# Kernel tuning notes

Measured on AMD Instinct MI355X. Metric: run time of the kernel, lower is better.

## Reference

```python
import math
import jax, jax.numpy as jnp
from jax import lax
import numpy as np

D_MODEL = 2048
BATCH = 2
SEQ = 8192
DEPTH = 4

MIX_WIDTH = D_MODEL
N_MIXERS = 4
GROUP_WIDTH = MIX_WIDTH // N_MIXERS
HEAD_DIM = 128
N_HEADS = GROUP_WIDTH // HEAD_DIM
LRU_BLOCKS = 8
LRU_BLOCK_DIM = GROUP_WIDTH // LRU_BLOCKS
LRU_C = 8.0
SHORT_CONV = 4
FFN_CONV = 3
D_FF = ((8 * D_MODEL // 3 + 255) // 256) * 256
FOX_BLOCK = 128
GDN_CHUNK = 64
DILATED_PAIRS = ((128, 1), (512, 4), (2048, 16))
EPS = 1e-6
NEG_INF = -1e30

IN_SIZES = (GROUP_WIDTH, GROUP_WIDTH,
            3 * GROUP_WIDTH, N_HEADS,
            3 * GROUP_WIDTH, GROUP_WIDTH, N_HEADS, N_HEADS,
            3 * GROUP_WIDTH)
IN_COLS = sum(IN_SIZES)


def rmsnorm(x, gain):
    xf = x.astype(jnp.float32)
    y = xf * lax.rsqrt(jnp.mean(xf * xf, axis=-1, keepdims=True) + EPS)
    return (y * gain).astype(x.dtype)


def group_rmsnorm(y, gain, group):
    B, T, W = y.shape
    yg = y.astype(jnp.float32).reshape(B, T, W // group, group)
    yg = yg * lax.rsqrt(jnp.mean(yg * yg, axis=-1, keepdims=True) + EPS)
    return yg.reshape(B, T, W) * gain


def causal_dwconv(x, w, b=None):
    K = w.shape[0]
    T = x.shape[1]
    xp = jnp.pad(x, ((0, 0), (K - 1, 0), (0, 0)))
    y = sum(xp[:, k:k + T, :] * w[k] for k in range(K))
    return y if b is None else y + b


def split_cols(z, sizes):
    idx = np.cumsum(sizes)[:-1].tolist()
    return jnp.split(z, idx, axis=-1)


def to_heads(z):
    B, T, W = z.shape
    return z.reshape(B, T, W // HEAD_DIM, HEAD_DIM).transpose(0, 2, 1, 3)


def from_heads(z):
    B, H, T, d = z.shape
    return z.transpose(0, 2, 1, 3).reshape(B, T, H * d)


def l2norm(t):
    return t * lax.rsqrt(jnp.sum(t * t, axis=-1, keepdims=True) + EPS)


def rg_lru(xa, conv_w, conv_b, wa, ba, wx, bx, lam):
    B, T, W = xa.shape
    xc = causal_dwconv(xa, conv_w, conv_b).astype(jnp.float32)
    xb = xc.reshape(B, T, LRU_BLOCKS, LRU_BLOCK_DIM)
    r = jax.nn.sigmoid(jnp.einsum('btnc,ncd->btnd', xb, wa).reshape(B, T, W) + ba)
    i = jax.nn.sigmoid(jnp.einsum('btnc,ncd->btnd', xb, wx).reshape(B, T, W) + bx)
    log_a = -LRU_C * r * jax.nn.softplus(-lam)
    a = jnp.exp(log_a)
    u = jnp.sqrt(-jnp.expm1(2.0 * log_a)) * (i * xc)

    def combine(left, right):
        a_l, h_l = left
        a_r, h_r = right
        return a_l * a_r, a_r * h_l + h_r

    _, h = lax.associative_scan(combine, (a, u), axis=1)
    return h


def forgetting_attention(q, k, v, log_f):
    B, H, T, hd = q.shape
    nb = T // FOX_BLOCK
    c = jnp.cumsum(log_f, axis=-1)
    q = q * hd ** -0.5
    qb = jnp.moveaxis(q.reshape(B, H, nb, FOX_BLOCK, hd), 2, 0)
    cb = jnp.moveaxis(c.reshape(B, H, nb, FOX_BLOCK), 2, 0)
    starts = jnp.arange(nb) * FOX_BLOCK
    kpos = jnp.arange(T)

    def block(args):
        q_blk, c_blk, start = args
        s = jnp.einsum('bhqd,bhkd->bhqk', q_blk, k).astype(jnp.float32)
        s = s + c_blk[..., :, None] - c[..., None, :]
        qpos = start + jnp.arange(FOX_BLOCK)
        s = jnp.where(kpos[None, :] <= qpos[:, None], s, NEG_INF)
        p = jax.nn.softmax(s, axis=-1)
        return jnp.einsum('bhqk,bhkd->bhqd', p.astype(v.dtype), v)

    o = lax.map(block, (qb, cb, starts))
    return jnp.moveaxis(o, 0, 2).reshape(B, H, T, hd)


def gated_delta_rule(q, k, v, g, beta):
    B, H, T, dk = q.shape
    dv = v.shape[-1]
    C = GDN_CHUNK
    N = T // C
    q = q * dk ** -0.5
    qc = q.reshape(B, H, N, C, dk)
    kc = k.reshape(B, H, N, C, dk)
    vc = v.reshape(B, H, N, C, dv)
    bc = beta.reshape(B, H, N, C)
    gc = jnp.cumsum(g.reshape(B, H, N, C), axis=-1)
    tril = jnp.tril(jnp.ones((C, C), bool))
    strict = jnp.tril(jnp.ones((C, C), bool), -1)
    diff = gc[..., :, None] - gc[..., None, :]
    decay = jnp.where(tril, jnp.exp(jnp.where(tril, diff, 0.0)), 0.0)
    kbeta = kc * bc[..., None]
    vbeta = vc * bc[..., None]
    kk = jnp.einsum('bhnid,bhnjd->bhnij', kbeta, kc) * decay
    a_mat = jnp.where(strict, kk, 0.0) + jnp.eye(C, dtype=jnp.float32)
    rhs = jnp.concatenate([vbeta, kbeta * jnp.exp(gc)[..., None]], axis=-1)
    sol = lax.linalg.triangular_solve(a_mat, rhs, left_side=True, lower=True, unit_diagonal=True)
    u, w = sol[..., :dv], sol[..., dv:]
    qk = jnp.where(tril, jnp.einsum('bhnid,bhnjd->bhnij', qc, kc) * decay, 0.0)
    xs = tuple(jnp.moveaxis(t, 2, 0) for t in (qc, kc, u, w, qk, gc))

    def step(S, inp):
        q_i, k_i, u_i, w_i, qk_i, g_i = inp
        v_new = u_i - jnp.einsum('bhcd,bhde->bhce', w_i, S)
        o_inter = jnp.einsum('bhcd,bhde->bhce', q_i * jnp.exp(g_i)[..., None], S)
        o = o_inter + jnp.einsum('bhij,bhje->bhie', qk_i, v_new)
        g_last = g_i[..., -1:]
        S = S * jnp.exp(g_last)[..., None] + jnp.einsum(
            'bhcd,bhce->bhde', k_i * jnp.exp(g_last - g_i)[..., None], v_new)
        return S, o

    S0 = jnp.zeros((B, H, dk, dv), jnp.float32)
    _, o = lax.scan(step, S0, xs)
    return jnp.moveaxis(o, 0, 2).reshape(B, H, T, dv)


def gated_deltanet(qkv, z, beta_logit, alpha_logit, conv_w, a_log, dt_bias, norm_g):
    qkv = jax.nn.silu(causal_dwconv(qkv, conv_w)).astype(jnp.float32)
    q, k, v = [to_heads(t) for t in jnp.split(qkv, 3, axis=-1)]
    q, k = l2norm(q), l2norm(k)
    beta = jax.nn.sigmoid(beta_logit.astype(jnp.float32)).transpose(0, 2, 1)
    g = (-jnp.exp(a_log) * jax.nn.softplus(alpha_logit.astype(jnp.float32) + dt_bias)).transpose(0, 2, 1)
    o = gated_delta_rule(q, k, v, g, beta)
    o = o * lax.rsqrt(jnp.mean(o * o, axis=-1, keepdims=True) + EPS) * norm_g
    o = o * jax.nn.silu(to_heads(z).astype(jnp.float32))
    return from_heads(o)


def window_attention_lse(q, k, v, span):
    *lead, L, hd = q.shape
    nl = len(lead)
    n = -(-L // span)
    padw = [(0, 0)] * nl + [(0, n * span - L), (0, 0)]

    def blocks(t):
        return jnp.pad(t, padw).reshape(*lead, n, span, hd)

    def with_prev(t):
        prev = jnp.pad(t, [(0, 0)] * nl + [(1, 0), (0, 0), (0, 0)])[..., :-1, :, :]
        return jnp.concatenate([prev, t], axis=-2)

    qb = blocks(q * hd ** -0.5)
    kk = with_prev(blocks(k))
    vv = with_prev(blocks(v))
    s = jnp.einsum('...nqd,...nkd->...nqk', qb, kk).astype(jnp.float32)
    i = jnp.arange(span)[:, None]
    j = jnp.arange(2 * span)[None, :]
    dist = i + span - j
    key_pos = jnp.arange(n)[:, None, None] * span - span + j
    mask = (dist >= 0) & (dist <= span) & (key_pos >= 0)
    s = jnp.where(mask, s, NEG_INF)
    m = jnp.max(s, axis=-1, keepdims=True)
    p = jnp.exp(s - m)
    den = jnp.sum(p, axis=-1, keepdims=True)
    out = jnp.einsum('...nqk,...nkd->...nqd', p.astype(v.dtype), vv) / den.astype(v.dtype)
    lse = (m + jnp.log(den))[..., 0]
    out = out.reshape(*lead, n * span, hd)[..., :L, :]
    lse = lse.reshape(*lead, n * span)[..., :L]
    return out, lse


def dilated_branch(q, k, v, window, dil):
    B, H, T, hd = q.shape
    Td = T // dil

    def to_res(t):
        return t.reshape(B, H, Td, dil, hd).swapaxes(2, 3)

    o, lse = window_attention_lse(to_res(q), to_res(k), to_res(v), window // dil)
    return o.swapaxes(2, 3).reshape(B, H, T, hd), lse.swapaxes(2, 3).reshape(B, H, T)


def dilated_attention(q, k, v):
    outs, lses = [], []
    for window, dil in DILATED_PAIRS:
        o, lse = dilated_branch(q, k, v, window, dil)
        outs.append(o)
        lses.append(lse)
    wts = jax.nn.softmax(jnp.stack(lses), axis=0)
    return jnp.einsum('gbht,gbhtd->bhtd', wts.astype(q.dtype), jnp.stack(outs))


def conv_ffn(h, w_up, conv_w, conv_b, w_down):
    u = causal_dwconv(h @ w_up, conv_w, conv_b)
    up, gate = jnp.split(u, 2, axis=-1)
    return (jax.nn.silu(gate) * up) @ w_down


def setup_inputs(seed: int = 0) -> dict:
    key = jax.random.key(seed)
    ks = iter(jax.random.split(key, 32))
    f32 = jnp.float32

    def nrm(shape, scale):
        return scale * jax.random.normal(next(ks), shape, f32)

    def gain(shape):
        return 1.0 + 0.02 * jax.random.normal(next(ks), shape, f32)

    res_scale = (2 * DEPTH) ** -0.5
    x = jax.random.normal(next(ks), (BATCH, SEQ, D_MODEL), f32)
    norm_mix = gain((DEPTH, D_MODEL))
    w_in = nrm((DEPTH, D_MODEL, IN_COLS), D_MODEL ** -0.5)
    lru_conv_w = nrm((DEPTH, SHORT_CONV, GROUP_WIDTH), SHORT_CONV ** -0.5)
    lru_conv_b = nrm((DEPTH, GROUP_WIDTH), 0.01)
    lru_wa = nrm((DEPTH, LRU_BLOCKS, LRU_BLOCK_DIM, LRU_BLOCK_DIM), LRU_BLOCK_DIM ** -0.5)
    lru_ba = nrm((DEPTH, GROUP_WIDTH), 0.01)
    lru_wx = nrm((DEPTH, LRU_BLOCKS, LRU_BLOCK_DIM, LRU_BLOCK_DIM), LRU_BLOCK_DIM ** -0.5)
    lru_bx = nrm((DEPTH, GROUP_WIDTH), 0.01)
    a_c = jax.random.uniform(next(ks), (DEPTH, GROUP_WIDTH), f32, 0.9, 0.999)
    a_base = a_c ** (1.0 / LRU_C)
    lru_lambda = jnp.log(a_base) - jnp.log1p(-a_base)
    fox_f_bias = 3.0 + nrm((DEPTH, N_HEADS), 0.5)
    gdn_conv_w = nrm((DEPTH, SHORT_CONV, 3 * GROUP_WIDTH), SHORT_CONV ** -0.5)
    gdn_a_log = jnp.log(jax.random.uniform(next(ks), (DEPTH, N_HEADS), f32, 1.0, 16.0))
    dt = jnp.exp(jax.random.uniform(next(ks), (DEPTH, N_HEADS), f32, math.log(1e-3), math.log(1e-1)))
    gdn_dt_bias = dt + jnp.log(-jnp.expm1(-dt))
    gdn_norm = gain((DEPTH, HEAD_DIM))
    norm_a = gain((DEPTH, GROUP_WIDTH))
    norm_b = gain((DEPTH, GROUP_WIDTH))
    norm_d = gain((DEPTH, GROUP_WIDTH))
    w_out = nrm((DEPTH, MIX_WIDTH, D_MODEL), MIX_WIDTH ** -0.5 * res_scale)
    norm_ffn = gain((DEPTH, D_MODEL))
    ffn_w_up = nrm((DEPTH, D_MODEL, 2 * D_FF), D_MODEL ** -0.5)
    ffn_conv_w = nrm((DEPTH, FFN_CONV, 2 * D_FF), FFN_CONV ** -0.5)
    ffn_conv_b = nrm((DEPTH, 2 * D_FF), 0.01)
    ffn_w_down = nrm((DEPTH, D_FF, D_MODEL), D_FF ** -0.5 * res_scale)
    norm_final = gain((D_MODEL,))
    return {"x": x, "norm_mix": norm_mix, "w_in": w_in,
            "lru_conv_w": lru_conv_w, "lru_conv_b": lru_conv_b,
            "lru_wa": lru_wa, "lru_ba": lru_ba, "lru_wx": lru_wx, "lru_bx": lru_bx,
            "lru_lambda": lru_lambda, "fox_f_bias": fox_f_bias,
            "gdn_conv_w": gdn_conv_w, "gdn_a_log": gdn_a_log, "gdn_dt_bias": gdn_dt_bias,
            "gdn_norm": gdn_norm, "norm_a": norm_a, "norm_b": norm_b, "norm_d": norm_d,
            "w_out": w_out, "norm_ffn": norm_ffn, "ffn_w_up": ffn_w_up,
            "ffn_conv_w": ffn_conv_w, "ffn_conv_b": ffn_conv_b, "ffn_w_down": ffn_w_down,
            "norm_final": norm_final}

# ... rest of the reference not shown
```

## Files before the change

### kernel.hip

```cpp
#include <hip/hip_runtime.h>
#include <hip/hip_cooperative_groups.h>
#include <cstdio>
#include <cstdint>
namespace cg = cooperative_groups;
namespace pg8 {
#define PG8_LAS __attribute__((address_space(3)))
typedef unsigned short bf16_t;
typedef short bf16x8 __attribute__((ext_vector_type(8)));
typedef float f32x4 __attribute__((ext_vector_type(4)));
typedef unsigned u32x4 __attribute__((ext_vector_type(4)));
constexpr int BM = 256, BK = 64, HALF = 128, HTB = HALF * BK * 2  , STAGE_BYTES = 8 * HTB, NXCD = 8, WGM = 8;

__host__ __device__ __forceinline__ int lds_byte(int r, int c) { const int st = (r >> 4) * 2 + (c >> 5), rr = r & 15, cc = c & 31, ob = rr * 64 + cc * 2; return st * 1024 + (ob ^ (((ob >> 9) & 1) << 5)); }
__host__ __device__ __forceinline__ void stage_rc(int b, int& R, int& C) { const int st = b / 1024, sb = b % 1024, swz = sb ^ (((sb >> 9) & 1) << 5); R = (st >> 1) * 16 + swz / 64; C = (st & 1) * 32 + (swz % 64) / 2; }
__host__ __device__ __forceinline__ int perm32(int rho) { const int n = rho >> 4, i = rho & 15; return 8 * (i >> 2) + 4 * n + (i & 3); }

struct Unit { int pm, pn; };
struct Gemm { const bf16_t* A; const bf16_t* Bt; int M, N, K; };

struct StaticOrder {
    int nM, nN, nwg, G, c;
    __host__ __device__ void init(int M, int N, int G_, int c_) { nM = M / BM; nN = N / BM; nwg = nM * nN; G = G_; c = c_; }
    __host__ __device__ bool next(int i, Unit& u) const {
        const long L = (long)i * G + c; if (L >= nwg) return false;
// ... 157 lines not shown
#undef PG8_WAIT_V
#undef PG8_WAIT_L
#undef PG8_BAR
#undef PG8_SCHED
}
}

#define LAS __attribute__((address_space(3)))
typedef unsigned short bf16_t;
typedef short bf16x8 __attribute__((ext_vector_type(8)));
typedef short s16x4 __attribute__((ext_vector_type(4)));
typedef float f32x4 __attribute__((ext_vector_type(4)));
typedef float f32x16 __attribute__((ext_vector_type(16)));
typedef unsigned u32x4 __attribute__((ext_vector_type(4)));
typedef unsigned u32x2 __attribute__((ext_vector_type(2)));

constexpr int NB = 2, T = 8192, M = NB * T, DM = 2048, NZ = 6144, DFF = 5632, NFF2 = 11264, DEPTH = 4;
constexpr int WIN_COLS = 6156;
constexpr int ZC_AX = 0, ZC_AG = 512, ZC_BQ = 1024, ZC_BK = 1536, ZC_BV = 2048, ZC_CQ = 2560, ZC_CZ = 4096, ZC_DQ = 4608, ZC_DK = 5120, ZC_DV = 5632;
constexpr float EPS = 1e-6f;
constexpr int NTHR = 512;

constexpr size_t MiB = 1u << 20;
constexpr size_t WS_CTL = 0, WS_WIN = 1 * MiB, WS_WOUT = 97 * MiB, WS_WUP = 129 * MiB, WS_WDN = 305 * MiB, WS_WG = 393 * MiB, WS_HB = 394 * MiB, WS_ACT = 458 * MiB;
constexpr size_t WS_Z = 634 * MiB, WS_Y = 826 * MiB, WS_GL = 890 * MiB, WS_FOXC = 891 * MiB, WS_LRUA = 892 * MiB, WS_LRUU = 924 * MiB, WS_LAGG = 956 * MiB;
constexpr size_t WS_GREC = 957 * MiB, WS_GU = 1013 * MiB, WS_GLAST = 1045 * MiB, WS_OC = 1046 * MiB, WS_OD = 1078 * MiB, WS_LSE = 1126 * MiB, WS_END = 1127 * MiB;
constexpr size_t WS_U = 634 * MiB;
constexpr int GREC_BYTES = 57344;

constexpr int LDS_BYTES = 147456;
constexpr int LDS_MISC = 140 * 1024;

__device__ __forceinline__ unsigned f2bf(float f) { unsigned u = __builtin_bit_cast(unsigned, f); return (u + 0x7fffu + ((u >> 16) & 1u)) >> 16; }
__device__ __forceinline__ unsigned pk2(float lo, float hi) { return f2bf(lo) | (f2bf(hi) << 16); }
__device__ __forceinline__ float bf2f(unsigned short u) { return __builtin_bit_cast(float, (unsigned)u << 16); }
__device__ __forceinline__ float bflo(unsigned w) { return __builtin_bit_cast(float, w << 16); }
__device__ __forceinline__ float bfhi(unsigned w) { return __builtin_bit_cast(float, w & 0xffff0000u); }
__device__ __forceinline__ float wave_sum(float v) {
#pragma unroll
    for (int o = 1; o < 64; o <<= 1) v += __shfl_xor(v, o);
    return v;
}
__device__ __forceinline__ float sigmoidf_(float x) { return 1.0f / (1.0f + __expf(-x)); }
__device__ __forceinline__ float siluf_(float x) { return x / (1.0f + __expf(-x)); }
__device__ __forceinline__ float softplusf_(float x) { return fmaxf(x, 0.f) + log1pf(__expf(-fabsf(x))); }
__device__ __forceinline__ float gelu_tanh(float x) { const float u = 0.7978845608028654f * (x + 0.044715f * x * x * x); return 0.5f * x * (1.0f + tanhf(u)); }
__device__ __forceinline__ int perm32(int p) { const int g = p >> 3, j = p & 7; return (j < 4) ? (4 * g + j) : (16 + 4 * g + (j - 4)); }
__device__ __forceinline__ int invperm32(int x) { return (x < 16) ? (8 * (x >> 2) + (x & 3)) : (8 * ((x - 16) >> 2) + 4 + (x & 3)); }

struct Params {
    const float* in[25];
    float* out;
    unsigned char* ws;
};
struct Ctx {
    const LAS unsigned* tab;
    __device__ __forceinline__ unsigned long long ld(int i) const {
        const LAS unsigned* t = tab; asm volatile("" : "+v"(t));
        const unsigned lo = __builtin_amdgcn_readfirstlane(t[2 * i]), hi = __builtin_amdgcn_readfirstlane(t[2 * i + 1]);
        return ((unsigned long long)hi << 32) | lo;
    }
    __device__ __forceinline__ const float* in(int i) const { return (const float*)ld(i); }
    __device__ __forceinline__ float* out() const { return (float*)ld(25); }
    __device__ __forceinline__ unsigned char* ws() const { return (unsigned char*)ld(26); }
};

__device__ __forceinline__ void p0_item(const float* W, int ldw, int ncol0, bf16_t* WT, int K, int nrow0, int k0, LAS float* scr, int lane) {
#pragma unroll 8
    for (int i = 0; i < 32; ++i) { const int kk = 2 * i + (lane >> 5); scr[kk * 33 + (lane & 31)] = W[(size_t)(k0 + kk) * ldw + ncol0 + (lane & 31)]; }
    asm volatile("s_waitcnt lgkmcnt(0)" ::: "memory");
    const int c = lane & 7;
#pragma unroll
    for (int j = 0; j < 4; ++j) {
        const int n = (lane >> 3) + 8 * j; const LAS float* s = scr + (8 * c) * 33 + n;
        u32x4 o; o.x = pk2(s[0 * 33], s[1 * 33]); o.y = pk2(s[2 * 33], s[3 * 33]); o.z = pk2(s[4 * 33], s[5 * 33]); o.w = pk2(s[6 * 33], s[7 * 33]);
        *(u32x4*)(WT + (size_t)(nrow0 + n) * K + k0 + 8 * c) = o;
    }
    asm volatile("s_waitcnt lgkmcnt(0)" ::: "memory");
}
__device__ __forceinline__ int win_orig_col(int p) { return p < 2560 ? p : (p < 4096 ? p + 4 : (p < 4608 ? p + 4 : p + 12)); }

__device__ __forceinline__ void p0_prologue(const Ctx& P, LAS unsigned char* lds, int gw, int NGW, int wave, int lane) {
    LAS float* scr = (LAS float*)(lds + wave * 16384);
    constexpr int I_IN = (DM / 64) * (NZ / 32), I_OUT = (DM / 64) * (DM / 32), I_UP = (DM / 64) * (NFF2 / 32), I_DN = (DFF / 64) * (DM / 32);
    constexpr int PER_L = I_IN + I_OUT + I_UP + I_DN;
    unsigned char* ws = P.ws();
    for (int it = gw; it < PER_L * DEPTH; it += NGW) {
        const int l = it / PER_L; int r = it % PER_L;
        if (r < I_IN) { const int nblk = NZ / 32, kb = r / nblk, nb = r % nblk;
            p0_item(P.in(2) + (size_t)l * DM * WIN_COLS, WIN_COLS, win_orig_col(32 * nb), (bf16_t*)(ws + WS_WIN) + (size_t)l * NZ * DM, DM, 32 * nb, 64 * kb, scr, lane); continue; }
        r -= I_IN;
        if (r < I_OUT) { const int nblk = DM / 32, kb = r / nblk, nb = r % nblk;
            p0_item(P.in(18) + (size_t)l * DM * DM, DM, 32 * nb, (bf16_t*)(ws + WS_WOUT) + (size_t)l * DM * DM, DM, 32 * nb, 64 * kb, scr, lane); continue; }
        r -= I_OUT;
        if (r < I_UP) { const int nblk = NFF2 / 32, kb = r / nblk, nb = r % nblk;
            p0_item(P.in(20) + (size_t)l * DM * NFF2, NFF2, 32 * nb, (bf16_t*)(ws + WS_WUP) + (size_t)l * NFF2 * DM, DM, 32 * nb, 64 * kb, scr, lane); continue; }
        r -= I_UP;
        { const int nblk = DM / 32, kb = r / nblk, nb = r % nblk;
            p0_item(P.in(23) + (size_t)l * DFF * DM, DM, 32 * nb, (bf16_t*)(ws + WS_WDN) + (size_t)l * DM * DFF, DFF, 32 * nb, 64 * kb, scr, lane); }
    }
    float* WG = (float*)(ws + WS_WG);
    const int gt = gw * 64 + lane, NGT = NGW * 64;
    for (int i = gt; i < DEPTH * 12 * DM; i += NGT) {
        const int l = i / (12 * DM), j = (i / DM) % 12, k = i % DM;
        const int col = (j < 4) ? (2560 + j) : (j < 8 ? 4612 + (j - 4) : 4616 + (j - 8));
        WG[i] = P.in(2)[(size_t)l * DM * WIN_COLS + (size_t)k * WIN_COLS + col];
    }
}

template <bool GATES>
__device__ __forceinline__ void norm_phase(const float* src, float* copy_dst, const float* gain, bf16_t* HB, const float* WGl, float* GL,
                                           LAS unsigned char* lds, int tid, int wave, int lane, int bid, int nblk) {
    LAS float* wg = (LAS float*)lds;
    if (GATES) {
        for (int i = tid; i < 12 * DM / 4; i += NTHR) ((LAS f32x4*)wg)[i] = ((const f32x4*)WGl)[i];
        __syncthreads();
    }
    f32x4 gv[8];
#pragma unroll
    for (int j = 0; j < 8; ++j) gv[j] = ((const f32x4*)gain)[lane + 64 * j];
    for (int m = bid * 8 + wave; m < M; m += nblk * 8) {
        const f32x4* xr = (const f32x4*)(src + (size_t)m * DM);
        f32x4 v[8]; float ss = 0.f;
#pragma unroll
        for (int j = 0; j < 8; ++j) { v[j] = xr[lane + 64 * j]; ss += (v[j].x * v[j].x + v[j].y * v[j].y) + (v[j].z * v[j].z + v[j].w * v[j].w); }
        if (copy_dst) {
            f32x4* cr = (f32x4*)(copy_dst + (size_t)m * DM);
#pragma unroll
            for (int j = 0; j < 8; ++j) cr[lane + 64 * j] = v[j];
        }
        const float rs = rsqrtf(wave_sum(ss) * (1.0f / DM) + EPS);
        u32x2* o8 = (u32x2*)(HB + (size_t)m * DM);
// ... 89 lines not shown
    asm volatile("s_waitcnt vmcnt(0)" ::: "memory");
    __syncthreads();
    if (threadIdx.x == 0) {
        unsigned* bar = b.bar;
        __builtin_amdgcn_s_waitcnt(0);
        unsigned nloc = b.st[0], nx = b.st[1];
        if (nloc == 0u) { xcd_barrier_complete(bar, b.x, nloc, nx); b.st[0] = nloc; b.st[1] = nx; }
        const unsigned old = xb_add(&bar[XB_XSUB(b.x)], 1u);
        const unsigned gen = old / nloc;
        if (old + 1u == (gen + 1u) * nloc) {
            __builtin_amdgcn_fence(__ATOMIC_RELEASE, "agent");
            asm volatile("s_waitcnt vmcnt(0)" ::: "memory");
            const unsigned og = xb_add(&bar[XB_TOP], 1u);
            const unsigned tg = og / nx;
            if (og + 1u == (tg + 1u) * nx) xb_add(&bar[XB_TOPGEN], 1u);
            else XB_SPIN(xb_ld(&bar[XB_TOPGEN]) == tg, bar);
            __builtin_amdgcn_fence(__ATOMIC_ACQUIRE, "agent");
            xb_add(&bar[XB_XGEN(b.x)], 1u);
            asm volatile("s_waitcnt vmcnt(0)" ::: "memory");
        } else {
            XB_SPIN(xb_ld(&bar[XB_XGEN(b.x)]) == gen, bar);
            __builtin_amdgcn_fence(__ATOMIC_ACQUIRE, "agent");
            asm volatile("s_waitcnt vmcnt(0)" ::: "memory");
        }
    }
    __syncthreads();
}

__device__ __forceinline__ void lru_chunk_unit(const Ctx& P, int l, int unit, LAS unsigned char* lds, int tid, int wave, int lane) {
    const bf16_t* Z = (const bf16_t*)(P.ws() + WS_Z);
    float* LA = (float*)(P.ws() + WS_LRUA); float* LU = (float*)(P.ws() + WS_LRUU); float* AGG = (float*)(P.ws() + WS_LAGG);
    const int b = unit >> 7, ck = unit & 127, t0 = ck * 64; const size_t m0 = (size_t)b * T + t0;
    const int ch = tid;
    const float* cw = P.in(3) + (size_t)l * 4 * 512; const float cb = P.in(4)[l * 512 + ch];
    const float w0 = cw[ch], w1 = cw[512 + ch], w2 = cw[1024 + ch], w3 = cw[1536 + ch];
    LAS float* xw = (LAS float*)(lds + wave * 16384);
    float x3 = 0.f, x2 = 0.f, x1 = 0.f;
    if (t0 > 0) { x3 = bf2f(Z[(m0 - 3) * NZ + ZC_AX + ch]); x2 = bf2f(Z[(m0 - 2) * NZ + ZC_AX + ch]); x1 = bf2f(Z[(m0 - 1) * NZ + ZC_AX + ch]); }
#pragma unroll 4
    for (int t = 0; t < 64; ++t) {
        const float x0 = bf2f(Z[(m0 + t) * NZ + ZC_AX + ch]);
        xw[t * 64 + lane] = cb + w0 * x3 + w1 * x2 + w2 * x1 + w3 * x0;
        x3 = x2; x2 = x1; x1 = x0;
    }
    asm volatile("s_waitcnt lgkmcnt(0)" ::: "memory");
    const float* wa = P.in(5) + ((size_t)l * 8 + wave) * 4096; const float* wx = P.in(7) + ((size_t)l * 8 + wave) * 4096;
    const float ba = P.in(6)[l * 512 + ch], bx = P.in(8)[l * 512 + ch];
    const float lam = P.in(9)[l * 512 + ch]; const float sp = softplusf_(-lam);
    float h = 0.f, ap = 1.f;
    for (int half = 0; half < 2; ++half) {
        float ra[32], ia[32];
#pragma unroll
        for (int t = 0; t < 32; ++t) { ra[t] = ba; ia[t] = bx; }
        for (int c = 0; c < 64; c += 4) {
            const float a0 = wa[(c + 0) * 64 + lane], a1 = wa[(c + 1) * 64 + lane], a2 = wa[(c + 2) * 64 + lane], a3 = wa[(c + 3) * 64 + lane];
            const float b0 = wx[(c + 0) * 64 + lane], b1 = wx[(c + 1) * 64 + lane], b2 = wx[(c + 2) * 64 + lane], b3 = wx[(c + 3) * 64 + lane];
#pragma unroll
            for (int t = 0; t < 32; ++t) {
                const f32x4 xv = *(const LAS f32x4*)(xw + (half * 32 + t) * 64 + c);
                ra[t] += xv.x * a0 + xv.y * a1 + xv.z * a2 + xv.w * a3;
                ia[t] += xv.x * b0 + xv.y * b1 + xv.z * b2 + xv.w * b3;
            }
        }
#pragma unroll
        for (int t = 0; t < 32; ++t) {
            const int tt = half * 32 + t;
            const float r = sigmoidf_(ra[t]), ig = sigmoidf_(ia[t]);
            const float log_a = -8.0f * r * sp;
            const float a = __expf(log_a);
            const float u = sqrtf(-expm1f(2.0f * log_a)) * (ig * xw[tt * 64 + lane]);
            LA[(m0 + tt) * 512 + ch] = a; LU[(m0 + tt) * 512 + ch] = u;
            h = a * h + u; ap *= a;
        }
    }
    AGG[((size_t)unit * 2 + 0) * 512 + ch] = ap; AGG[((size_t)unit * 2 + 1) * 512 + ch] = h;
}

__device__ __forceinline__ void fox_cumsum_unit(const Ctx& P, int l, int unit, LAS unsigned char* lds, int tid, int wave, int lane) {
    const float* GL = (const float*)(P.ws() + WS_GL); float* FC = (float*)(P.ws() + WS_FOXC);
    const int b = unit >> 2, hh = unit & 3; const float fb = P.in(10)[l * 4 + hh];
    LAS float* wtot = (LAS float*)lds;
    float v[16]; float s = 0.f;
#pragma unroll
    for (int i = 0; i < 16; ++i) { const float x = GL[((size_t)b * T + tid * 16 + i) * 16 + hh] + fb; const float lf = fminf(x, 0.f) - log1pf(__expf(-fabsf(x))); s += lf; v[i] = s; }
    float sc = s;
#pragma unroll
    for (int o = 1; o < 64; o <<= 1) { const float n = __shfl_up(sc, o); if (lane >= o) sc += n; }
    __syncthreads();
    if (lane == 63) wtot[wave] = sc;
    __syncthreads();
    float base = sc - s;
    for (int w = 0; w < wave; ++w) base += wtot[w];
#pragma unroll
    for (int i = 0; i < 16; ++i) FC[((size_t)unit) * T + tid * 16 + i] = base + v[i];
    __syncthreads();
}

__device__ __forceinline__ void gdn_prep_unit(const Ctx& P, int l, int unit, LAS unsigned char* lds, int tid, int wave, int lane) {
    const bf16_t* Z = (const bf16_t*)(P.ws() + WS_Z); const float* GL = (const float*)(P.ws() + WS_GL);
    const int bh = unit >> 7, n = unit & 127, b = bh >> 2, hh = bh & 3; const size_t m0 = (size_t)b * T + n * 64;
    LAS float* Kf = (LAS float*)lds; LAS float* Qf = Kf + 64 * 132; LAS float* Vf = Qf + 64 * 132; LAS float* KK = Vf + 64 * 132; LAS float* QKm = KK + 64 * 68;
    LAS float* gcs = QKm + 64 * 68; LAS float* bet = gcs + 64; LAS float* eg = bet + 64;
    __syncthreads();
    {
        const int ch = tid & 127, tg = tid >> 7, tb = tg * 16;
        const float* cw = P.in(11) + (size_t)l * 4 * 1536;
#pragma unroll
        for (int part = 0; part < 3; ++part) {
            const int cc = part * 512 + hh * 128 + ch; const int zc = ZC_CQ + cc;
            const float w0 = cw[cc], w1 = cw[1536 + cc], w2 = cw[3072 + cc], w3 = cw[4608 + cc];
            float x3 = 0.f, x2 = 0.f, x1 = 0.f;
            if (n * 64 + tb > 0) { x3 = bf2f(Z[(m0 + tb - 3) * NZ + zc]); x2 = bf2f(Z[(m0 + tb - 2) * NZ + zc]); x1 = bf2f(Z[(m0 + tb - 1) * NZ + zc]); }
            LAS float* dst = (part == 0) ? Qf : (part == 1 ? Kf : Vf);
#pragma unroll 4
            for (int t = 0; t < 16; ++t) {
                const float x0 = bf2f(Z[(m0 + tb + t) * NZ + zc]);
                dst[(tb + t) * 132 + ch] = siluf_(w0 * x3 + w1 * x2 + w2 * x1 + w3 * x0);
                x3 = x2; x2 = x1; x1 = x0;
            }
        }
        if (tid < 64) {
            const float bl = GL[(m0 + tid) * 16 + 4 + hh], al = GL[(m0 + tid) * 16 + 8 + hh];
            const float g = -__expf(P.in(12)[l * 4 + hh]) * softplusf_(al + P.in(13)[l * 4 + hh]);
            float sc = g;
#pragma unroll
            for (int o = 1; o < 64; o <<= 1) { const float nn = __shfl_up(sc, o); if (lane >= o) sc += nn; }
            gcs[tid] = sc; eg[tid] = __expf(sc); bet[tid] = sigmoidf_(bl);
        }
    }
    __syncthreads();
    {
        const int row = tid >> 2, j = tid & 3; LAS float* base = (row < 64) ? (Qf + row * 132) : (Kf + (row - 64) * 132);
        float ss = 0.f;
#pragma unroll 8
        for (int e = 0; e < 32; ++e) { const float x = base[4 * e + j]; ss += x * x; }
        ss += __shfl_xor(ss, 1); ss += __shfl_xor(ss, 2);
        const float rn = rsqrtf(ss + EPS) * ((row < 64) ? 0.08838834764831845f : 1.0f);
#pragma unroll 8
        for (int e = 0; e < 32; ++e) base[4 * e + j] *= rn;
    }
    __syncthreads();
    {
        const int ti = tid >> 3, tj = tid & 7;
        float akk[8], aqk[8];
#pragma unroll
        for (int jj = 0; jj < 8; ++jj) { akk[jj] = 0.f; aqk[jj] = 0.f; }
        for (int d = 0; d < 128; d += 4) {
            const f32x4 ki = *(const LAS f32x4*)(Kf + ti * 132 + d), qi = *(const LAS f32x4*)(Qf + ti * 132 + d);
#pragma unroll
            for (int jj = 0; jj < 8; ++jj) {
                const f32x4 kj = *(const LAS f32x4*)(Kf + (8 * jj + tj) * 132 + d);
// ... 121 lines not shown

    f32x16 O[4];
#pragma unroll
    for (int mt = 0; mt < 4; ++mt)
#pragma unroll
        for (int r = 0; r < 16; ++r) O[mt][r] = 0.f;
    float m_run = -INFINITY, l_run = 0.f;

    __syncthreads();
    gload(kt_lo); lstore(0);
    __syncthreads();

    const int gq = lane >> 4, li = lane & 15, tq = li >> 2, tp = li & 3;
    const int vbase_lane = (4 * (gq >> 1) + tq) * AT_VSTR + (16 * (gq & 1) + 4 * tp) * 2;

    for (int kt = kt_lo; kt <= kt_hi; ++kt) {
        const int buf = (kt - kt_lo) & 1;
        if (kt < kt_hi) gload(kt + 1);
        const bool need = (MODE == 0) ? (64 * kt <= mq_hi) : ((64 * kt + 63 >= mq_lo - 128) && (64 * kt <= mq_hi));
        if (need) {
            const LAS unsigned char* kb = lds + AT_K0 + buf * AT_KBUF + ql * AT_KSTR + hi * 16;
            f32x16 p0, p1;
#pragma unroll
            for (int r = 0; r < 16; ++r) { p0[r] = 0.f; p1[r] = 0.f; }
#pragma unroll
            for (int ks = 0; ks < 8; ++ks) {
                const bf16x8 a0 = *(const LAS bf16x8*)(kb + ks * 32);
                const bf16x8 a1 = *(const LAS bf16x8*)(kb + 32 * AT_KSTR + ks * 32);
                p0 = __builtin_amdgcn_mfma_f32_32x32x16_bf16(a0, qf[ks], p0, 0, 0, 0);
                p1 = __builtin_amdgcn_mfma_f32_32x32x16_bf16(a1, qf[ks], p1, 0, 0, 0);
            }
            const LAS float* cb = (const LAS float*)(lds + AT_C0) + buf * 64;
            float mx = -INFINITY;
#pragma unroll
            for (int a = 0; a < 4; ++a) {
                f32x4 c0 = {0.f, 0.f, 0.f, 0.f}, c1 = {0.f, 0.f, 0.f, 0.f};
                if (MODE == 0) { c0 = *(const LAS f32x4*)(cb + 8 * a + 4 * hi); c1 = *(const LAS f32x4*)(cb + 32 + 8 * a + 4 * hi); }
#pragma unroll
                for (int e = 0; e < 4; ++e) {
                    const int r = 4 * a + e; const int k0 = 64 * kt + 8 * a + 4 * hi + e, k1 = k0 + 32;
                    float s0 = p0[r] * SC2, s1 = p1[r] * SC2;
                    if (MODE == 0) { s0 += cq2 - c0[e]; s1 += cq2 - c1[e]; }
                    const bool ok0 = (MODE == 0) ? (k0 <= mq) : (k0 <= mq && mq - k0 <= 128);
                    const bool ok1 = (MODE == 0) ? (k1 <= mq) : (k1 <= mq && mq - k1 <= 128);
                    s0 = ok0 ? s0 : -INFINITY; s1 = ok1 ? s1 : -INFINITY;
                    p0[r] = s0; p1[r] = s1; mx = fmaxf(mx, fmaxf(s0, s1));
                }
            }
            mx = fmaxf(mx, __shfl_xor(mx, 32));
            const float m_new = fmaxf(m_run, mx);
            const float m_use = (m_new == -INFINITY) ? 0.f : m_new;
            const float alpha = __builtin_amdgcn_exp2f(m_run - m_use);
            float ls = 0.f;
#pragma unroll
            for (int r = 0; r < 16; ++r) { p0[r] = __builtin_amdgcn_exp2f(p0[r] - m_use); p1[r] = __builtin_amdgcn_exp2f(p1[r] - m_use); ls += p0[r] + p1[r]; }
            l_run = l_run * alpha + ls; m_run = m_new;
#pragma unroll
            for (int mt = 0; mt < 4; ++mt)
#pragma unroll
                for (int r = 0; r < 16; ++r) O[mt][r] *= alpha;
            bf16x8 pf[4];
#pragma unroll
            for (int s = 0; s < 4; ++s) {
                u32x4 w;
                if (s < 2) { w.x = pk2(p0[8 * s + 0], p0[8 * s + 1]); w.y = pk2(p0[8 * s + 2], p0[8 * s + 3]); w.z = pk2(p0[8 * s + 4], p0[8 * s + 5]); w.w = pk2(p0[8 * s + 6], p0[8 * s + 7]); }
                else { const int s2 = s - 2; w.x = pk2(p1[8 * s2 + 0], p1[8 * s2 + 1]); w.y = pk2(p1[8 * s2 + 2], p1[8 * s2 + 3]); w.z = pk2(p1[8 * s2 + 4], p1[8 * s2 + 5]); w.w = pk2(p1[8 * s2 + 6], p1[8 * s2 + 7]); }
                pf[s] = __builtin_bit_cast(bf16x8, w);
            }
            const LAS unsigned char* vb = lds + AT_V0 + buf * AT_VBUF + vbase_lane;
#pragma unroll
            for (int mt = 0; mt < 4; ++mt)
#pragma unroll
                for (int s = 0; s < 4; ++s) {
                    const s16x4 lo = vtr(vb + (16 * s) * AT_VSTR + mt * 64);
                    const s16x4 hi4 = vtr(vb + (16 * s + 8) * AT_VSTR + mt * 64);
                    const bf16x8 vf = {lo[0], lo[1], lo[2], lo[3], hi4[0], hi4[1], hi4[2], hi4[3]};
                    O[mt] = __builtin_amdgcn_mfma_f32_32x32x16_bf16(vf, pf[s], O[mt], 0, 0, 0);
                }
        }
        if (kt < kt_hi) lstore(buf ^ 1);
        __syncthreads();
    }
    const float l_tot = l_run + __shfl_xor(l_run, 32);
    const float inv = 1.0f / l_tot;
    const size_t orow = rowbase + (size_t)mq * dil;
    if (MODE == 0) {
        float ss = 0.f;
#pragma unroll
        for (int mt = 0; mt < 4; ++mt)
#pragma unroll
            for (int r = 0; r < 16; ++r) { O[mt][r] *= inv; ss += O[mt][r] * O[mt][r]; }
        ss += __shfl_xor(ss, 32);
        const float rn = rsqrtf(ss * (1.0f / 128.0f) + EPS);
// ... 325 lines not shown
#ifndef SK_D3
                if (u >= 288 && u < 1056) {
                    const int i = u - 288; const int bh = i & 7, j = i >> 3;
                    const int br = j >> 5, k = j & 31;
                    const int dil = (br == 0) ? 1 : (br == 1 ? 4 : 16);
                    const int nqb = 32 / dil;
                    const int res = k / nqb, qb = k % nqb;
                    attn_unit<1>(P, l, lds, tid, wave, lane, bh >> 2, bh & 3, dil, res, qb * 256, br);
                } else
#endif
#ifndef SK_D4
                if (u >= 1056) lru_final_unit(P, l, u - 1056, tid, wave, lane);
#else
                {}
#endif
            }
            }
        }
        GSYNC();
#ifndef SK_E
        { FRESH() finalize_phase(P, l, wave, lane, bid, nblk);
#ifdef DUP_E
          finalize_phase(P, l, wave, lane, bid, nblk);
#endif
        }
#endif
        GSYNC();
#ifndef SK_F
        { FRESH()
            pg8::Gemm g{(const bf16_t*)(WSP + WS_Y), (const bf16_t*)(WSP + WS_WOUT) + (size_t)l * DM * DM, M, DM, DM};
            pg8::StaticOrder S; S.init(M, DM, nblk, bid);
            EpiResAdd E{XP, DM};
            pg8::gemm_phase<EpiResAdd, pg8::StaticOrder, true, true>(lds, g, S, E);
        }
#endif
        GSYNC();
#ifndef SK_G
        { FRESH() norm_phase<false>(XP, nullptr, P.in(19) + l * DM, (bf16_t*)(WSP + WS_HB), nullptr, nullptr, lds, tid, wave, lane, bid, nblk);
#ifdef DUP_G
          norm_phase<false>(XP, nullptr, P.in(19) + l * DM, (bf16_t*)(WSP + WS_HB), nullptr, nullptr, lds, tid, wave, lane, bid, nblk);
#endif
        }
#endif
        GSYNC();
#ifndef SK_H
        { FRESH()
            pg8::Gemm g{(const bf16_t*)(WSP + WS_HB), (const bf16_t*)(WSP + WS_WUP) + (size_t)l * NFF2 * DM, M, NFF2, DM};
            pg8::StaticOrder S; S.init(M, NFF2, nblk, bid);
            pg8::EpiBf16<0> E{(bf16_t*)(WSP + WS_U), NFF2, nullptr, 0, 0, 1.f};
            pg8::gemm_phase<pg8::EpiBf16<0>, pg8::StaticOrder, true, true>(lds, g, S, E);
#ifdef DUP_H
            __syncthreads();
            pg8::gemm_phase<pg8::EpiBf16<0>, pg8::StaticOrder, true, true>(lds, g, S, E);
#endif
        }
#endif
        GSYNC();
#ifndef SK_I
        { FRESH() ffn_act_phase(P, l, tid, bid, nblk);
#ifdef DUP_I
          ffn_act_phase(P, l, tid, bid, nblk);
#endif
        }
#endif
        GSYNC();
#ifndef SK_J
        { FRESH()
            pg8::Gemm g{(const bf16_t*)(WSP + WS_ACT), (const bf16_t*)(WSP + WS_WDN) + (size_t)l * DM * DFF, M, DM, DFF};
            pg8::StaticOrder S; S.init(M, DM, nblk, bid);
            EpiResAdd E{XP, DM};
            pg8::gemm_phase<EpiResAdd, pg8::StaticOrder, true, true>(lds, g, S, E);
        }
#endif
        GSYNC();
    }
#ifndef SK_FN
    { int tid = threadIdx.x; asm volatile("" : "+v"(tid)); const int lane = tid & 63, wave = __builtin_amdgcn_readfirstlane(tid >> 6);
      final_norm_phase(XP, P.in(24), wave, lane, bid, nblk); }
#endif
}

extern "C" void kernel_launch(void* const* d_in, const int* in_sizes, int n_in, void* d_out, int out_size, void* d_ws, size_t ws_size, hipStream_t stream) {
    static int grid_blocks = 0;
    if (grid_blocks == 0) {
        if (n_in != 25 || ws_size < WS_END) { fprintf(stderr, "kernel_launch: unexpected inputs (n_in %d, ws %zu < %zu)\n", n_in, ws_size, (size_t)WS_END); grid_blocks = -1; return; }
        int dev = 0, cus = 0, per_cu = 0;
        (void)hipGetDevice(&dev);
        (void)hipDeviceGetAttribute(&cus, hipDeviceAttributeMultiprocessorCount, dev);
        if (hipFuncSetAttribute((const void*)fwd_megakernel, hipFuncAttributeMaxDynamicSharedMemorySize, LDS_BYTES) != hipSuccess) { fprintf(stderr, "kernel_launch: hipFuncSetAttribute failed\n"); grid_blocks = -1; return; }
        if (hipOccupancyMaxActiveBlocksPerMultiprocessor(&per_cu, (const void*)fwd_megakernel, NTHR, LDS_BYTES) != hipSuccess || per_cu < 1) { fprintf(stderr, "kernel_launch: occupancy query says %d\n", per_cu); per_cu = 1; }
        (void)hipGetLastError();
        grid_blocks = cus * per_cu;
        if (grid_blocks > 256) grid_blocks = 256;
    }
    if (grid_blocks < 0) return;
    (void)hipMemsetAsync((char*)d_ws + WS_CTL, 0, 65536, stream);
    Params p{};
    for (int i = 0; i < 25; ++i) p.in[i] = (const float*)d_in[i];
    p.out = (float*)d_out; p.ws = (unsigned char*)d_ws;
    void* args[] = {&p};
    hipError_t e = hipLaunchCooperativeKernel((const void*)fwd_megakernel, dim3(grid_blocks), dim3(NTHR), args, LDS_BYTES, stream);
    if (e != hipSuccess) fprintf(stderr, "cooperative launch failed: %s (grid %d)\n", hipGetErrorString(e), grid_blocks);
}
```

Measured before the change: 11.67 ms.

## Vectorize weight transpose, conv loads, and skip rescale in attention interior tiles

Several independent changes land together. The bf16 packing now uses the native convert builtin, and the prologue weight-transpose tiles grow to 64x64 with float4 global loads. The RG-LRU and DeltaNet short-conv paths switch to 8-channel vectorized loads with register sliding windows. The attention loop gets an interior-tile fast path without masking and skips rescaling O when the running max is unchanged. DUP_F/DUP_J timing probes are also added behind macros, and the larger scratch stride raises per-wave LDS use.

After: 10.72 ms. 8.1% less time.

```diff
diff --git a/kernel.hip b/kernel.hip
--- a/kernel.hip
+++ b/kernel.hip
@@ -213,7 +213,8 @@
 constexpr int LDS_MISC = 140 * 1024;
 
 __device__ __forceinline__ unsigned f2bf(float f) { unsigned u = __builtin_bit_cast(unsigned, f); return (u + 0x7fffu + ((u >> 16) & 1u)) >> 16; }
-__device__ __forceinline__ unsigned pk2(float lo, float hi) { return f2bf(lo) | (f2bf(hi) << 16); }
+typedef float f32x2_t __attribute__((ext_vector_type(2))); typedef __bf16 bf16x2_t __attribute__((ext_vector_type(2)));
+__device__ __forceinline__ unsigned pk2(float lo, float hi) { const f32x2_t v = {lo, hi}; const bf16x2_t b = __builtin_convertvector(v, bf16x2_t); return __builtin_bit_cast(unsigned, b); }
 __device__ __forceinline__ float bf2f(unsigned short u) { return __builtin_bit_cast(float, (unsigned)u << 16); }
 __device__ __forceinline__ float bflo(unsigned w) { return __builtin_bit_cast(float, w << 16); }
 __device__ __forceinline__ float bfhi(unsigned w) { return __builtin_bit_cast(float, w & 0xffff0000u); }
@@ -247,14 +248,22 @@
 };
 
 __device__ __forceinline__ void p0_item(const float* W, int ldw, int ncol0, bf16_t* WT, int K, int nrow0, int k0, LAS float* scr, int lane) {
-#pragma unroll 8
-    for (int i = 0; i < 32; ++i) { const int kk = 2 * i + (lane >> 5); scr[kk * 33 + (lane & 31)] = W[(size_t)(k0 + kk) * ldw + ncol0 + (lane & 31)]; }
+    {
+        const int row = lane >> 4, c4 = (lane & 15) * 4;
+        const float* src = W + (size_t)(k0 + row) * ldw + ncol0 + c4;
+#pragma unroll
+        for (int i = 0; i < 16; ++i) {
+            const f32x4 v = *(const f32x4*)(src + (size_t)(4 * i) * ldw);
+            LAS float* d = scr + (4 * i + row) * 65 + c4;
+            d[0] = v.x; d[1] = v.y; d[2] = v.z; d[3] = v.w;
+        }
+    }
     asm volatile("s_waitcnt lgkmcnt(0)" ::: "memory");
-    const int c = lane & 7;
-#pragma unroll
-    for (int j = 0; j < 4; ++j) {
-        const int n = (lane >> 3) + 8 * j; const LAS float* s = scr + (8 * c) * 33 + n;
-        u32x4 o; o.x = pk2(s[0 * 33], s[1 * 33]); o.y = pk2(s[2 * 33], s[3 * 33]); o.z = pk2(s[4 * 33], s[5 * 33]); o.w = pk2(s[6 * 33], s[7 * 33]);
+    const int c = lane & 7, ns = lane >> 3;
+#pragma unroll
+    for (int j = 0; j < 8; ++j) {
+        const int n = ns + 8 * j; const LAS float* s = scr + (8 * c) * 65 + n;
+        u32x4 o; o.x = pk2(s[0 * 65], s[1 * 65]); o.y = pk2(s[2 * 65], s[3 * 65]); o.z = pk2(s[4 * 65], s[5 * 65]); o.w = pk2(s[6 * 65], s[7 * 65]);
         *(u32x4*)(WT + (size_t)(nrow0 + n) * K + k0 + 8 * c) = o;
     }
     asm volatile("s_waitcnt lgkmcnt(0)" ::: "memory");
@@ -262,23 +271,23 @@
 __device__ __forceinline__ int win_orig_col(int p) { return p < 2560 ? p : (p < 4096 ? p + 4 : (p < 4608 ? p + 4 : p + 12)); }
 
 __device__ __forceinline__ void p0_prologue(const Ctx& P, LAS unsigned char* lds, int gw, int NGW, int wave, int lane) {
-    LAS float* scr = (LAS float*)(lds + wave * 16384);
-    constexpr int I_IN = (DM / 64) * (NZ / 32), I_OUT = (DM / 64) * (DM / 32), I_UP = (DM / 64) * (NFF2 / 32), I_DN = (DFF / 64) * (DM / 32);
+    LAS float* scr = (LAS float*)(lds + wave * 16640);
+    constexpr int I_IN = (DM / 64) * (NZ / 64), I_OUT = (DM / 64) * (DM / 64), I_UP = (DM / 64) * (NFF2 / 64), I_DN = (DFF / 64) * (DM / 64);
     constexpr int PER_L = I_IN + I_OUT + I_UP + I_DN;
     unsigned char* ws = P.ws();
     for (int it = gw; it < PER_L * DEPTH; it += NGW) {
         const int l = it / PER_L; int r = it % PER_L;
-        if (r < I_IN) { const int nblk = NZ / 32, kb = r / nblk, nb = r % nblk;
-            p0_item(P.in(2) + (size_t)l * DM * WIN_COLS, WIN_COLS, win_orig_col(32 * nb), (bf16_t*)(ws + WS_WIN) + (size_t)l * NZ * DM, DM, 32 * nb, 64 * kb, scr, lane); continue; }
+        if (r < I_IN) { const int nblk = NZ / 64, kb = r / nblk, nb = r % nblk;
+            p0_item(P.in(2) + (size_t)l * DM * WIN_COLS, WIN_COLS, win_orig_col(64 * nb), (bf16_t*)(ws + WS_WIN) + (size_t)l * NZ * DM, DM, 64 * nb, 64 * kb, scr, lane); continue; }
         r -= I_IN;
-        if (r < I_OUT) { const int nblk = DM / 32, kb = r / nblk, nb = r % nblk;
-            p0_item(P.in(18) + (size_t)l * DM * DM, DM, 32 * nb, (bf16_t*)(ws + WS_WOUT) + (size_t)l * DM * DM, DM, 32 * nb, 64 * kb, scr, lane); continue; }
+        if (r < I_OUT) { const int nblk = DM / 64, kb = r / nblk, nb = r % nblk;
+            p0_item(P.in(18) + (size_t)l * DM * DM, DM, 64 * nb, (bf16_t*)(ws + WS_WOUT) + (size_t)l * DM * DM, DM, 64 * nb, 64 * kb, scr, lane); continue; }
         r -= I_OUT;
-        if (r < I_UP) { const int nblk = NFF2 / 32, kb = r / nblk, nb = r % nblk;
-            p0_item(P.in(20) + (size_t)l * DM * NFF2, NFF2, 32 * nb, (bf16_t*)(ws + WS_WUP) + (size_t)l * NFF2 * DM, DM, 32 * nb, 64 * kb, scr, lane); continue; }
+        if (r < I_UP) { const int nblk = NFF2 / 64, kb = r / nblk, nb = r % nblk;
+            p0_item(P.in(20) + (size_t)l * DM * NFF2, NFF2, 64 * nb, (bf16_t*)(ws + WS_WUP) + (size_t)l * NFF2 * DM, DM, 64 * nb, 64 * kb, scr, lane); continue; }
         r -= I_UP;
-        { const int nblk = DM / 32, kb = r / nblk, nb = r % nblk;
-            p0_item(P.in(23) + (size_t)l * DFF * DM, DM, 32 * nb, (bf16_t*)(ws + WS_WDN) + (size_t)l * DM * DFF, DFF, 32 * nb, 64 * kb, scr, lane); }
+        { const int nblk = DM / 64, kb = r / nblk, nb = r % nblk;
+            p0_item(P.in(23) + (size_t)l * DFF * DM, DM, 64 * nb, (bf16_t*)(ws + WS_WDN) + (size_t)l * DM * DFF, DFF, 64 * nb, 64 * kb, scr, lane); }
     }
     float* WG = (float*)(ws + WS_WG);
     const int gt = gw * 64 + lane, NGT = NGW * 64;
@@ -434,18 +443,34 @@
     float* LA = (float*)(P.ws() + WS_LRUA); float* LU = (float*)(P.ws() + WS_LRUU); float* AGG = (float*)(P.ws() + WS_LAGG);
     const int b = unit >> 7, ck = unit & 127, t0 = ck * 64; const size_t m0 = (size_t)b * T + t0;
     const int ch = tid;
-    const float* cw = P.in(3) + (size_t)l * 4 * 512; const float cb = P.in(4)[l * 512 + ch];
-    const float w0 = cw[ch], w1 = cw[512 + ch], w2 = cw[1024 + ch], w3 = cw[1536 + ch];
     LAS float* xw = (LAS float*)(lds + wave * 16384);
-    float x3 = 0.f, x2 = 0.f, x1 = 0.f;
-    if (t0 > 0) { x3 = bf2f(Z[(m0 - 3) * NZ + ZC_AX + ch]); x2 = bf2f(Z[(m0 - 2) * NZ + ZC_AX + ch]); x1 = bf2f(Z[(m0 - 1) * NZ + ZC_AX + ch]); }
-#pragma unroll 4
-    for (int t = 0; t < 64; ++t) {
-        const float x0 = bf2f(Z[(m0 + t) * NZ + ZC_AX + ch]);
-        xw[t * 64 + lane] = cb + w0 * x3 + w1 * x2 + w2 * x1 + w3 * x0;
-        x3 = x2; x2 = x1; x1 = x0;
-    }
-    asm volatile("s_waitcnt lgkmcnt(0)" ::: "memory");
+    {
+        const int cg8 = tid & 63, tg = tid >> 6, c0 = 8 * cg8, tb = 8 * tg;
+        const float* cw = P.in(3) + (size_t)l * 4 * 512 + c0; const float* cbp = P.in(4) + l * 512 + c0;
+        f32x4 w[4][2], bb[2];
+#pragma unroll
+        for (int k = 0; k < 4; ++k) { w[k][0] = *(const f32x4*)(cw + k * 512); w[k][1] = *(const f32x4*)(cw + k * 512 + 4); }
+        bb[0] = *(const f32x4*)cbp; bb[1] = *(const f32x4*)(cbp + 4);
+        u32x4 r[11];
+#pragma unroll
+        for (int j = 0; j < 11; ++j) {
+            const int tt = t0 + tb + j - 3;
+            if (tt >= 0) r[j] = *(const u32x4*)(Z + (m0 + tb + j - 3) * NZ + ZC_AX + c0); else r[j] = (u32x4){0u, 0u, 0u, 0u};
+        }
+        LAS float* xt = (LAS float*)(lds + (cg8 >> 3) * 16384) + (c0 & 63);
+#pragma unroll
+        for (int t = 0; t < 8; ++t) {
+            f32x4 o0, o1;
+#pragma unroll
+            for (int q = 0; q < 4; ++q) {
+                const float lo = bb[q >> 1][(2 * q) & 3] + w[0][q >> 1][(2 * q) & 3] * bflo(r[t][q]) + w[1][q >> 1][(2 * q) & 3] * bflo(r[t + 1][q]) + w[2][q >> 1][(2 * q) & 3] * bflo(r[t + 2][q]) + w[3][q >> 1][(2 * q) & 3] * bflo(r[t + 3][q]);
+                const float hi = bb[q >> 1][(2 * q + 1) & 3] + w[0][q >> 1][(2 * q + 1) & 3] * bfhi(r[t][q]) + w[1][q >> 1][(2 * q + 1) & 3] * bfhi(r[t + 1][q]) + w[2][q >> 1][(2 * q + 1) & 3] * bfhi(r[t + 2][q]) + w[3][q >> 1][(2 * q + 1) & 3] * bfhi(r[t + 3][q]);
+                if (q < 2) { o0[2 * q] = lo; o0[2 * q + 1] = hi; } else { o1[2 * (q - 2)] = lo; o1[2 * (q - 2) + 1] = hi; }
+            }
+            *(LAS f32x4*)(xt + (tb + t) * 64) = o0; *(LAS f32x4*)(xt + (tb + t) * 64 + 4) = o1;
+        }
+    }
+    __syncthreads();
     const float* wa = P.in(5) + ((size_t)l * 8 + wave) * 4096; const float* wx = P.in(7) + ((size_t)l * 8 + wave) * 4096;
     const float ba = P.in(6)[l * 512 + ch], bx = P.in(8)[l * 512 + ch];
     const float lam = P.in(9)[l * 512 + ch]; const float sp = softplusf_(-lam);
@@ -505,20 +530,31 @@
     LAS float* gcs = QKm + 64 * 68; LAS float* bet = gcs + 64; LAS float* eg = bet + 64;
     __syncthreads();
     {
-        const int ch = tid & 127, tg = tid >> 7, tb = tg * 16;
+        const int cg = tid & 15, tg = tid >> 4, tb = 2 * tg;
         const float* cw = P.in(11) + (size_t)l * 4 * 1536;
 #pragma unroll
         for (int part = 0; part < 3; ++part) {
-            const int cc = part * 512 + hh * 128 + ch; const int zc = ZC_CQ + cc;
-            const float w0 = cw[cc], w1 = cw[1536 + cc], w2 = cw[3072 + cc], w3 = cw[4608 + cc];
-            float x3 = 0.f, x2 = 0.f, x1 = 0.f;
-            if (n * 64 + tb > 0) { x3 = bf2f(Z[(m0 + tb - 3) * NZ + zc]); x2 = bf2f(Z[(m0 + tb - 2) * NZ + zc]); x1 = bf2f(Z[(m0 + tb - 1) * NZ + zc]); }
-            LAS float* dst = (part == 0) ? Qf : (part == 1 ? Kf : Vf);
-#pragma unroll 4
-            for (int t = 0; t < 16; ++t) {
-                const float x0 = bf2f(Z[(m0 + tb + t) * NZ + zc]);
-                dst[(tb + t) * 132 + ch] = siluf_(w0 * x3 + w1 * x2 + w2 * x1 + w3 * x0);
-                x3 = x2; x2 = x1; x1 = x0;
+            const int cc = part * 512 + hh * 128 + 8 * cg; const int zc = ZC_CQ + cc;
+            f32x4 w[4][2];
+#pragma unroll
+            for (int k = 0; k < 4; ++k) { w[k][0] = *(const f32x4*)(cw + k * 1536 + cc); w[k][1] = *(const f32x4*)(cw + k * 1536 + cc + 4); }
+            u32x4 r[5];
+#pragma unroll
+            for (int j = 0; j < 5; ++j) {
+                const int tt = n * 64 + tb + j - 3;
+                if (tt >= 0) r[j] = *(const u32x4*)(Z + (m0 + tb + j - 3) * NZ + zc); else r[j] = (u32x4){0u, 0u, 0u, 0u};
+            }
+            LAS float* dst = ((part == 0) ? Qf : (part == 1 ? Kf : Vf)) + 8 * cg;
+#pragma unroll
+            for (int t = 0; t < 2; ++t) {
+                f32x4 o0, o1;
+#pragma unroll
+                for (int q = 0; q < 4; ++q) {
+                    const float lo = w[0][q >> 1][(2 * q) & 3] * bflo(r[t][q]) + w[1][q >> 1][(2 * q) & 3] * bflo(r[t + 1][q]) + w[2][q >> 1][(2 * q) & 3] * bflo(r[t + 2][q]) + w[3][q >> 1][(2 * q) & 3] * bflo(r[t + 3][q]);
+                    const float hi = w[0][q >> 1][(2 * q + 1) & 3] * bfhi(r[t][q]) + w[1][q >> 1][(2 * q + 1) & 3] * bfhi(r[t + 1][q]) + w[2][q >> 1][(2 * q + 1) & 3] * bfhi(r[t + 2][q]) + w[3][q >> 1][(2 * q + 1) & 3] * bfhi(r[t + 3][q]);
+                    if (q < 2) { o0[2 * q] = siluf_(lo); o0[2 * q + 1] = siluf_(hi); } else { o1[2 * (q - 2)] = siluf_(lo); o1[2 * (q - 2) + 1] = siluf_(hi); }
+                }
+                *(LAS f32x4*)(dst + (tb + t) * 132) = o0; *(LAS f32x4*)(dst + (tb + t) * 132 + 4) = o1;
             }
         }
         if (tid < 64) {
@@ -706,6 +742,21 @@
             }
             const LAS float* cb = (const LAS float*)(lds + AT_C0) + buf * 64;
             float mx = -INFINITY;
+            const bool interior = (MODE == 0) ? (64 * kt + 63 <= mq_lo) : ((64 * kt + 63 <= mq_lo) && (mq_hi - 64 * kt <= 128));
+            if (interior) {
+#pragma unroll
+                for (int a = 0; a < 4; ++a) {
+                    f32x4 c0 = {0.f, 0.f, 0.f, 0.f}, c1 = {0.f, 0.f, 0.f, 0.f};
+                    if (MODE == 0) { c0 = *(const LAS f32x4*)(cb + 8 * a + 4 * hi); c1 = *(const LAS f32x4*)(cb + 32 + 8 * a + 4 * hi); }
+#pragma unroll
+                    for (int e = 0; e < 4; ++e) {
+                        const int r = 4 * a + e;
+                        float s0 = p0[r] * SC2, s1 = p1[r] * SC2;
+                        if (MODE == 0) { s0 += cq2 - c0[e]; s1 += cq2 - c1[e]; }
+                        p0[r] = s0; p1[r] = s1; mx = fmaxf(mx, fmaxf(s0, s1));
+                    }
+                }
+            } else
 #pragma unroll
             for (int a = 0; a < 4; ++a) {
                 f32x4 c0 = {0.f, 0.f, 0.f, 0.f}, c1 = {0.f, 0.f, 0.f, 0.f};
@@ -728,11 +779,14 @@
             float ls = 0.f;
 #pragma unroll
             for (int r = 0; r < 16; ++r) { p0[r] = __builtin_amdgcn_exp2f(p0[r] - m_use); p1[r] = __builtin_amdgcn_exp2f(p1[r] - m_use); ls += p0[r] + p1[r]; }
+            const float m_run_prev = m_run;
             l_run = l_run * alpha + ls; m_run = m_new;
+            if (!__all(m_new == m_run_prev)) {
 #pragma unroll
             for (int mt = 0; mt < 4; ++mt)
 #pragma unroll
                 for (int r = 0; r < 16; ++r) O[mt][r] *= alpha;
+            }
             bf16x8 pf[4];
 #pragma unroll
             for (int s = 0; s < 4; ++s) {
@@ -1124,6 +1178,11 @@
             pg8::StaticOrder S; S.init(M, DM, nblk, bid);
             EpiResAdd E{XP, DM};
             pg8::gemm_phase<EpiResAdd, pg8::StaticOrder, true, true>(lds, g, S, E);
+#ifdef DUP_F
+            __syncthreads();
+            EpiResAdd E2{(float*)(WSP + WS_ACT), DM};
+            pg8::gemm_phase<EpiResAdd, pg8::StaticOrder, true, true>(lds, g, S, E2);
+#endif
         }
 #endif
         GSYNC();
@@ -1162,6 +1221,11 @@
             pg8::StaticOrder S; S.init(M, DM, nblk, bid);
             EpiResAdd E{XP, DM};
             pg8::gemm_phase<EpiResAdd, pg8::StaticOrder, true, true>(lds, g, S, E);
+#ifdef DUP_J
+            __syncthreads();
+            EpiResAdd E2{(float*)(WSP + WS_Z), DM};
+            pg8::gemm_phase<EpiResAdd, pg8::StaticOrder, true, true>(lds, g, S, E2);
+#endif
         }
 #endif
         GSYNC();
```
